# Kernel tuning notes

Hardware: AMD Instinct MI355X
Metric: run time of the kernel (lower is better)

## Reference

```python
import numpy as np
import jax, jax.numpy as jnp
from jax import lax

D_MODEL = 2048
BATCH = 4
SEQ = 2048
DEPTH = 1

MEM_LEN = 256
NSA_HEADS = 16
NSA_GROUPS = 4
NSA_REP = NSA_HEADS // NSA_GROUPS
NSA_DK = 128
NSA_DV = 128
CMP_LEN = 32
CMP_STRIDE = 16
CMP_HIDDEN = 1024
SEL_LEN = 64
SEL_TOPK = 16
WIN = 512
WIN_QB = 128
SEL_QB = 32
RET_HEADS = 8
RET_DK = 128
RET_DV = 256
RET_CHUNK = 128
ROPE_BASE = 10000.0
X_HEADS = 4
X_DH = 128
D_FF = 4 * D_MODEL
EPS = 1e-6
NEG = -1e30
NSA_Q = NSA_HEADS * NSA_DK
NSA_KW = NSA_GROUPS * NSA_DK
NSA_VW = NSA_GROUPS * NSA_DV
NSA_GATE = NSA_HEADS * 3
RET_QK = RET_HEADS * RET_DK
RET_V = RET_HEADS * RET_DV
IN_SIZES = (NSA_Q, NSA_KW, NSA_VW, NSA_KW, NSA_VW, NSA_KW, NSA_VW, NSA_GATE,
            RET_QK, RET_QK, RET_V, RET_V, D_MODEL, D_MODEL)
IN_WIDTH = sum(IN_SIZES)


def rmsnorm(x, w):
    xf = x.astype(jnp.float32)
    y = xf * lax.rsqrt(jnp.mean(xf * xf, axis=-1, keepdims=True) + EPS)
    return (y * w.astype(jnp.float32)).astype(x.dtype)


def masked_softmax(s, mask):
    p = jax.nn.softmax(jnp.where(mask, s, NEG), axis=-1)
    return p * mask


def split_in(z):
    offs = np.cumsum(np.array(IN_SIZES))[:-1]
    return jnp.split(z, offs, axis=-1)


def nsa_compress(k, pe, w1, w2):
    B, T, G, d = k.shape
    n_cmp = (T - CMP_LEN) // CMP_STRIDE + 1
    idx = np.arange(n_cmp)[:, None] * CMP_STRIDE + np.arange(CMP_LEN)[None, :]
    blk = k[:, idx] + pe[None, None, :, None, :]
    blk = blk.transpose(0, 1, 3, 2, 4).reshape(B, n_cmp, G, CMP_LEN * d)
    return jax.nn.silu(blk @ w1) @ w2


def cmp_attention(q, kc, vc):
    T, n_cmp = q.shape[1], kc.shape[1]
    s = jnp.einsum('btgrd,bcgd->bgrtc', q, kc).astype(jnp.float32) * (NSA_DK ** -0.5)
    t = jnp.arange(T)
    end = jnp.arange(n_cmp) * CMP_STRIDE + CMP_LEN - 1
    mask = end[None, :] <= t[:, None]
    p = masked_softmax(s, mask)
    o = jnp.einsum('bgrtc,bcgd->btgrd', p.astype(vc.dtype), vc)
    return o, p


def select_blocks(p_cmp, T):
    n_cmp = p_cmp.shape[-1]
    n_sel = T // SEL_LEN
    cs = np.arange(n_cmp) * CMP_STRIDE
    js = np.arange(n_sel) * SEL_LEN
    ov = ((cs[:, None] < js[None, :] + SEL_LEN) & (cs[:, None] + CMP_LEN > js[None, :])).astype(np.float32)
    imp = jnp.einsum('bgrtc,cj->bgtj', p_cmp, jnp.asarray(ov))
    t = jnp.arange(T)
    cur = t // SEL_LEN
    j = jnp.arange(n_sel)
    forced = (j[None, :] == 0) | (j[None, :] == cur[:, None]) | (j[None, :] == cur[:, None] - 1)
    future = j[None, :] > cur[:, None]
    imp = jnp.where(forced, jnp.inf, jnp.where(future, -jnp.inf, imp))
    _, idx = lax.top_k(imp, min(SEL_TOPK, n_sel))
    return idx


def sel_attention(q, ks, vs, idx):
    B, T, G, R, d = q.shape
    dv = vs.shape[-1]
    n_sel = T // SEL_LEN
    n = idx.shape[-1]
    kb = ks.reshape(B, n_sel, SEL_LEN, G, d).transpose(0, 3, 1, 2, 4).reshape(B * G, n_sel, SEL_LEN, d)
    vb = vs.reshape(B, n_sel, SEL_LEN, G, dv).transpose(0, 3, 1, 2, 4).reshape(B * G, n_sel, SEL_LEN, dv)
    nq = T // SEL_QB
    qx = q.reshape(B, nq, SEL_QB, G, R, d).transpose(1, 0, 2, 3, 4, 5)
    ix = idx.reshape(B * G, nq, SEL_QB, n).transpose(1, 0, 2, 3)
    gather = jax.vmap(lambda tab, ii: tab[ii])

    def one(args):
        qb, ib, start = args
        kg = gather(kb, ib).reshape(B, G, SEL_QB, n * SEL_LEN, d)
        vg = gather(vb, ib).reshape(B, G, SEL_QB, n * SEL_LEN, dv)
        s = jnp.einsum('bqgrd,bgqkd->bgrqk', qb, kg).astype(jnp.float32) * (NSA_DK ** -0.5)
        tq = start + jnp.arange(SEL_QB)
        tk = (ib.reshape(B, G, SEL_QB, n)[..., None] * SEL_LEN + jnp.arange(SEL_LEN)).reshape(B, G, SEL_QB, n * SEL_LEN)
        mask = (tk <= tq[None, None, :, None])[:, :, None]
        p = masked_softmax(s, mask)
        return jnp.einsum('bgrqk,bgqkd->bqgrd', p.astype(vg.dtype), vg)

    o = lax.map(one, (qx, ix, jnp.arange(nq) * SEL_QB))
    return o.transpose(1, 0, 2, 3, 4, 5).reshape(B, T, G, R, dv)


def win_attention(q, kw, vw):
    B, T, G, R, d = q.shape
    nb = T // WIN_QB
    P = WIN // WIN_QB

    def band(x):
        xp = jnp.pad(x, ((0, 0), (WIN, 0), (0, 0), (0, 0))).reshape(B, nb + P, WIN_QB, G, x.shape[-1])
        return jnp.concatenate([xp[:, j:j + nb] for j in range(P + 1)], axis=2)

    kb, vb = band(kw), band(vw)
    qb = q.reshape(B, nb, WIN_QB, G, R, d)
    s = jnp.einsum('bnqgrd,bnkgd->bgrnqk', qb, kb).astype(jnp.float32) * (NSA_DK ** -0.5)
    blk = jnp.arange(nb)[:, None] * WIN_QB
    tq = blk + jnp.arange(WIN_QB)[None, :]
    tk = blk - WIN + jnp.arange((P + 1) * WIN_QB)[None, :]
    diff = tq[:, :, None] - tk[:, None, :]
    mask = (diff >= 0) & (diff < WIN) & (tk[:, None, :] >= 0)
    p = masked_softmax(s, mask)
    o = jnp.einsum('bgrnqk,bnkgd->bnqgrd', p.astype(vb.dtype), vb)
    return o.reshape(B, T, G, R, vw.shape[-1])


def rotary(x):
    T, d = x.shape[1], x.shape[-1]
    inv = ROPE_BASE ** (-jnp.arange(0, d, 2, dtype=jnp.float32) / d)
    ang = jnp.arange(T, dtype=jnp.float32)[:, None] * inv[None, :]
    cos, sin = jnp.cos(ang)[None, :, None, :], jnp.sin(ang)[None, :, None, :]
    xf = x.astype(jnp.float32)
    x1, x2 = xf[..., 0::2], xf[..., 1::2]
    return jnp.stack([x1 * cos - x2 * sin, x1 * sin + x2 * cos], axis=-1).reshape(xf.shape)


def retention(q, k, v, gn_w):
    B, T, H, dk = q.shape
    dv = v.shape[-1]
    C = RET_CHUNK
    nc = T // C
    qf = rotary(q)
    kf = rotary(k) * (dk ** -0.5)
    log_g = jnp.log1p(-jnp.exp2(-5.0 - jnp.arange(H, dtype=jnp.float32)))
    i = jnp.arange(C, dtype=jnp.float32)
    rel = i[:, None] - i[None, :]
    decay = jnp.where(rel >= 0, jnp.exp(log_g[:, None, None] * jnp.maximum(rel, 0.0)), 0.0)
    qc = qf.reshape(B, nc, C, H, dk)
    kc = kf.reshape(B, nc, C, H, dk)
    vc = v.astype(jnp.float32).reshape(B, nc, C, H, dv)
    s = jnp.einsum('bnchd,bnmhd->bhncm', qc, kc) * decay[:, None]
    o_intra = jnp.einsum('bhncm,bnmhe->bnche', s, vc)
    w_k = jnp.exp(log_g[:, None] * (C - 1 - i)[None, :])
    kv = jnp.einsum('bnmhd,bnmhe,hm->nbhde', kc, vc, w_k)
    g_chunk = jnp.exp(log_g * C)

    def step(state, kv_n):
        return state * g_chunk[None, :, None, None] + kv_n, state

    _, prev = lax.scan(step, jnp.zeros((B, H, dk, dv), jnp.float32), kv)
    w_q = jnp.exp(log_g[:, None] * (i + 1.0)[None, :])
    o_inter = jnp.einsum('bnchd,nbhde->bnche', qc, prev) * w_q.T[None, None, :, :, None]
    o = (o_intra + o_inter).reshape(B, T, H, dv)
    mu = jnp.mean(o, axis=-1, keepdims=True)
    var = jnp.mean(jnp.square(o - mu), axis=-1, keepdims=True)
    o = ((o - mu) * lax.rsqrt(var + EPS)).reshape(B, T, H * dv) * gn_w.astype(jnp.float32)
    return o.astype(v.dtype)


def hybrid_layer(h, mem, attn_norm_w, w_in, cmp_pe_k, cmp_w1_k, cmp_w2_k, cmp_pe_v, cmp_w1_v, cmp_w2_v,
                 w_a, ret_gn_w, w_b, w_out, x_norm_w, mem_norm_w, wq_x, wk_x, wv_x, wo_x,
                 mlp_norm_w, w_up, w_down):
    B, T, _ = h.shape
    G, R = NSA_GROUPS, NSA_REP
    n = rmsnorm(h, attn_norm_w)
    (q_n, k_c, v_c, k_s, v_s, k_w, v_w, g_nsa,
     q_r, k_r, v_r, g_r, gate_a, gate_b) = split_in(n @ w_in)
    q_n = q_n.reshape(B, T, G, R, NSA_DK)
    kv = lambda a, d: a.reshape(B, T, G, d)
    kc = nsa_compress(kv(k_c, NSA_DK), cmp_pe_k, cmp_w1_k, cmp_w2_k)
    vc = nsa_compress(kv(v_c, NSA_DV), cmp_pe_v, cmp_w1_v, cmp_w2_v)
    o_cmp, p_cmp = cmp_attention(q_n, kc, vc)
    idx = select_blocks(p_cmp, T)
    o_sel = sel_attention(q_n, kv(k_s, NSA_DK), kv(v_s, NSA_DV), idx)
    o_win = win_attention(q_n, kv(k_w, NSA_DK), kv(v_w, NSA_DV))
    g3 = jax.nn.sigmoid(g_nsa).reshape(B, T, G, R, 3)
    o_nsa = (g3[..., 0:1] * o_cmp + g3[..., 1:2] * o_sel + g3[..., 2:3] * o_win).reshape(B, T, NSA_HEADS * NSA_DV)
    o_ret = retention(q_r.reshape(B, T, RET_HEADS, RET_DK), k_r.reshape(B, T, RET_HEADS, RET_DK),
                      v_r.reshape(B, T, RET_HEADS, RET_DV), ret_gn_w)
    o_ret = jax.nn.silu(g_r) * o_ret
    merged = jax.nn.sigmoid(gate_a) * (o_nsa @ w_a) + jax.nn.sigmoid(gate_b) * (o_ret @ w_b)
    h = h + merged @ w_out
    nx = rmsnorm(h, x_norm_w)
    m = rmsnorm(mem, mem_norm_w)
    qx = (nx @ wq_x).reshape(B, T, X_HEADS, X_DH)
    kx = (m @ wk_x).reshape(B, m.shape[1], X_HEADS, X_DH)
    vx = (m @ wv_x).reshape(B, m.shape[1], X_HEADS, X_DH)
    sx = jnp.einsum('bthd,bmhd->bhtm', qx, kx).astype(jnp.float32) * (X_DH ** -0.5)
    px = jax.nn.softmax(sx, axis=-1).astype(vx.dtype)
    ox = jnp.einsum('bhtm,bmhd->bthd', px, vx).reshape(B, T, X_HEADS * X_DH)
    h = h + ox @ wo_x
    nm = rmsnorm(h, mlp_norm_w)
    h = h + jnp.square(jax.nn.relu(nm @ w_up)) @ w_down
    return h


def setup_inputs(seed: int = 0) -> dict:
    key = jax.random.key(seed)
    ks = iter(jax.random.split(key, 32))
    L = DEPTH
    f32 = jnp.float32

    def w(shape, fan_in):
        return jax.random.normal(next(ks), shape, f32) * (fan_in ** -0.5)

    def gain(shape):
        return 1.0 + 0.1 * jax.random.normal(next(ks), shape, f32)

    return {
        "x": jax.random.normal(next(ks), (BATCH, SEQ, D_MODEL), f32),
        "mem": jax.random.normal(next(ks), (BATCH, MEM_LEN, D_MODEL), f32),
        "attn_norm_w": gain((L, D_MODEL)),
        "w_in": w((L, D_MODEL, IN_WIDTH), D_MODEL),
        "cmp_pe_k": 0.02 * jax.random.normal(next(ks), (L, CMP_LEN, NSA_DK), f32),
        "cmp_w1_k": w((L, CMP_LEN * NSA_DK, CMP_HIDDEN), CMP_LEN * NSA_DK),
        "cmp_w2_k": w((L, CMP_HIDDEN, NSA_DK), CMP_HIDDEN),
        "cmp_pe_v": 0.02 * jax.random.normal(next(ks), (L, CMP_LEN, NSA_DV), f32),
        "cmp_w1_v": w((L, CMP_LEN * NSA_DV, CMP_HIDDEN), CMP_LEN * NSA_DV),
        "cmp_w2_v": w((L, CMP_HIDDEN, NSA_DV), CMP_HIDDEN),
        "w_a": w((L, NSA_HEADS * NSA_DV, D_MODEL), NSA_HEADS * NSA_DV),
        "ret_gn_w": gain((L, RET_V)),
        "w_b": w((L, RET_V, D_MODEL), RET_V),
        "w_out": w((L, D_MODEL, D_MODEL), D_MODEL),
        "x_norm_w": gain((L, D_MODEL)),
        "mem_norm_w": gain((L, D_MODEL)),
        "wq_x": w((L, D_MODEL, X_HEADS * X_DH), D_MODEL),
        "wk_x": w((L, D_MODEL, X_HEADS * X_DH), D_MODEL),
        "wv_x": w((L, D_MODEL, X_HEADS * X_DH), D_MODEL),
        "wo_x": w((L, X_HEADS * X_DH, D_MODEL), X_HEADS * X_DH),
# ... rest of the reference not shown
```

## Files before the change

### kernel.hip

```cpp
#include <hip/hip_runtime.h>
#include <hip/hip_cooperative_groups.h>
#include <cstdio>
namespace cg = cooperative_groups;

#ifndef ONE_LAUNCH
#define ONE_LAUNCH 1
#endif

#define DI __device__ __forceinline__
typedef unsigned short bfr;
using bf16x8 = __attribute__((ext_vector_type(8))) short;
using s16x4 = __attribute__((ext_vector_type(4))) short;
using f32x16 = __attribute__((ext_vector_type(16))) float;
using u32x4 = __attribute__((ext_vector_type(4))) unsigned;
#define MFMA(a, b, c) __builtin_amdgcn_mfma_f32_32x32x16_bf16((a), (b), (c), 0, 0, 0)

constexpr int DM = 2048, SEQ = 2048, NTOK = 8192;
constexpr int ZS = 15488;
constexpr int ZC_Q = 0, ZC_KC = 2048, ZC_VC = 2560, ZC_KS = 3072, ZC_VS = 3584, ZC_KW = 4096, ZC_VW = 4608,
              ZC_QR = 5120, ZC_KR = 6144, ZC_VR = 7168, ZC_GR = 9216, ZC_GA = 11264, ZC_GB = 13312, ZC_GN = 15360;
constexpr int NPHASE = 16;

constexpr int ZSP = 15616;
constexpr size_t SZ_WINT = (size_t)ZSP * 2048 * 2;
// ... 459 lines not shown
  u32x4 w;
  w[0] = pack2(v0[0], v0[1]); w[1] = pack2(v0[2], v0[3]); w[2] = pack2(v1[0], v1[1]); w[3] = pack2(v1[2], v1[3]);
  *(u32x4*)p = w;
}

DI void epi8_resid(const f32x4 (&acc)[2][2][4][2], int m0, int n0, int wr, int wc, int fr, int fq, const float* hsrc, float* hdst, bfr* hb, float* rowss) {
#pragma unroll
  for (int ai = 0; ai < 2; ++ai)
#pragma unroll
    for (int m = 0; m < 4; ++m) {
      const int row = m0 + ai * 128 + wr * 64 + m * 16 + fr;
      float ss = 0.f;
#pragma unroll
      for (int bj = 0; bj < 2; ++bj) {
        const int n = n0 + bj * 128 + wc * 32 + 8 * fq;
        const float* sp = hsrc + (size_t)row * 2048 + n;
        const f32x4 x0 = *(const f32x4*)sp, x1 = *(const f32x4*)(sp + 4);
        const f32x4 y0 = x0 + acc[ai][bj][m][0], y1 = x1 + acc[ai][bj][m][1];
        float* dp = hdst + (size_t)row * 2048 + n;
        *(f32x4*)dp = y0; *(f32x4*)(dp + 4) = y1;
        st_bf8(hb + (size_t)row * 2048 + n, y0, y1);
        ss += y0[0] * y0[0] + y0[1] * y0[1] + y0[2] * y0[2] + y0[3] * y0[3] + y1[0] * y1[0] + y1[1] * y1[1] + y1[2] * y1[2] + y1[3] * y1[3];
      }
      ss += __shfl_xor(ss, 16);
      ss += __shfl_xor(ss, 32);
      if (fq == 0) atomicAdd(rowss + row, ss);
    }
}
enum { MODE_WIN = 0, MODE_SEL = 1, MODE_X = 2, MODE_RET = 3 };
constexpr int KP = 136;

template <int MODE>
DI void attn_item(const Params& p, int item, char* smem, const int tid) {
  constexpr int VP = 136;
  bfr* Ks = (bfr*)smem;
  bfr* Vs = Ks + 64 * KP;
  const int w = tid >> 6, lane = tid & 63, r = lane & 31, h = lane >> 5;
  bfr* Qw = Vs + 64 * VP + w * 32 * KP;
  char* ws = p.ws;
  const bfr* z = (const bfr*)(ws + OFF_Z);

  int b, t0, tq0, jlo, jhi, head = 0, grp = 0, vh = 0;
  const bfr *qbase, *kbase, *vbase;
  int ldq, ldk;
  unsigned selm = 0, umask = 0xffffffffu;
  if (MODE == MODE_WIN) {
    const int tb = item >> 4, bg = item & 15;
    b = bg >> 2; grp = bg & 3; t0 = tb * 64; tq0 = t0 + 32 * (w >> 2); head = grp * 4 + (w & 3);
    qbase = z + (size_t)(b * SEQ + tq0) * ZS + ZC_Q + head * 128; ldq = ZS;
    kbase = z + (size_t)(b * SEQ) * ZS + ZC_KW + grp * 128;
    vbase = z + (size_t)(b * SEQ) * ZS + ZC_VW + grp * 128;
    ldk = ZS;
    jlo = (t0 - 511 > 0 ? t0 - 511 : 0) >> 6;
    jhi = tb;
  } else if (MODE == MODE_SEL) {
    const int tb = 31 - (item >> 4), bg = item & 15;
    b = bg >> 2; grp = bg & 3; t0 = tb * 64; tq0 = t0 + 32 * (w >> 2); head = grp * 4 + (w & 3);
    qbase = z + (size_t)(b * SEQ + tq0) * ZS + ZC_Q + head * 128; ldq = ZS;
    kbase = z + (size_t)(b * SEQ) * ZS + ZC_KS + grp * 128;
    vbase = z + (size_t)(b * SEQ) * ZS + ZC_VS + grp * 128;
    ldk = ZS;
    jlo = 0;
    jhi = tb;
    const unsigned* sm = (const unsigned*)(ws + OFF_SELM) + (b * 4 + grp) * SEQ;
    selm = sm[tq0 + r];
    unsigned u = sm[t0 + lane];
#pragma unroll
    for (int o = 32; o > 0; o >>= 1) u |= (unsigned)__shfl_xor((int)u, o);
    umask = (unsigned)__builtin_amdgcn_readfirstlane((int)u);
    umask &= (jhi >= 31) ? 0xffffffffu : ((1u << (jhi + 1)) - 1u);
  } else if (MODE == MODE_X) {
    const int tb = item >> 4, bh = item & 15;
    b = bh >> 2; head = bh & 3; t0 = tb * 256; tq0 = t0 + 32 * w;
    qbase = (const bfr*)(ws + OFF_QX) + (size_t)(b * SEQ + tq0) * 512 + head * 128; ldq = 512;
    kbase = (const bfr*)(ws + OFF_KX) + (size_t)(b * 256) * 512 + head * 128;
    vbase = (const bfr*)(ws + OFF_VX) + (size_t)(b * 256) * 512 + head * 128;
    ldk = 512;
    jlo = 0; jhi = 3;
  } else {
    const int tb = 7 - (item >> 6), rest = item & 63;
    b = rest >> 4; head = (rest >> 1) & 7; vh = rest & 1; t0 = tb * 256; tq0 = t0 + 32 * w;
    qbase = z + (size_t)(b * SEQ + tq0) * ZS + ZC_QR + head * 128; ldq = ZS;
    kbase = z + (size_t)(b * SEQ) * ZS + ZC_KR + head * 128;
    vbase = z + (size_t)(b * SEQ) * ZS + ZC_VR + head * 256 + vh * 128;
    ldk = ZS;
    jlo = 4 * tb; jhi = 4 * tb + 3;
  }
  const int tq = tq0 + r;

  f32x16 o[4];
#pragma unroll
  for (int dt = 0; dt < 4; ++dt)
#pragma unroll
    for (int i = 0; i < 16; ++i) o[dt][i] = 0.f;
  float m_run = -INFINITY, l_run = 0.f;
  float lg = 0.f;
  float rf[16];
  if (MODE == MODE_RET) {
    lg = log1pf(-exp2f(-5.f - (float)head)) * 1.4426950408889634f;
#pragma unroll
    for (int i = 0; i < 16; ++i) rf[i] = __builtin_amdgcn_exp2f(-lg * (float)crow(i, h));
  }

  u32x4 kreg[2], vreg[2];
  auto gload = [&](int j) {
    const int k0 = j * 64;
#pragma unroll
    for (int i = 0; i < 2; ++i) {
      const int c = tid + 512 * i, row = c >> 4, cc = c & 15;
      kreg[i] = *(const u32x4*)(kbase + (size_t)(k0 + row) * ldk + cc * 8);
      vreg[i] = *(const u32x4*)(vbase + (size_t)(k0 + row) * ldk + cc * 8);
    }
  };
  auto swrite = [&]() {
#pragma unroll
    for (int i = 0; i < 2; ++i) {
      const int c = tid + 512 * i, row = c >> 4, cc = c & 15;
      *(u32x4*)(Ks + row * KP + cc * 8) = kreg[i];
      *(u32x4*)(Vs + row * VP + cc * 8) = vreg[i];
    }
  };
  auto next_j = [&](int j) -> int {
    if (MODE == MODE_SEL) {
      const unsigned rem = (j >= 31) ? 0u : (umask & ~((2u << j) - 1u));
      return rem ? (__builtin_ctz(rem)) : 64;
    }
    return j + 1;
  };
  int j = jlo;
  if (MODE == MODE_SEL) j = __builtin_ctz(umask);
  gload(j);
  __syncthreads();
  {
    u32x4 qreg[8];
#pragma unroll
    for (int i = 0; i < 8; ++i) {
      const int c = lane + 64 * i, row = c >> 4, cc = c & 15;
      qreg[i] = *(const u32x4*)(qbase + (size_t)row * ldq + cc * 8);
    }
#pragma unroll
    for (int i = 0; i < 8; ++i) {
      const int c = lane + 64 * i, row = c >> 4, cc = c & 15;
      *(u32x4*)(Qw + row * KP + cc * 8) = qreg[i];
    }
  }
  const float csc = 0.08838834764831845f * 1.4426950408889634f;
  const int q4 = (lane & 15) >> 2, p4 = lane & 3, blk = (lane >> 4) & 1;
  if (MODE == MODE_RET) {
    const int c = t0 >> 8;
    if (c > 0) {
      bfr* Sb = Vs + 64 * VP + 8 * 32 * KP;
      const float* kvb = (const float*)(ws + OFF_RKV) + (size_t)((b * 8 + head) * 7) * (128 * 256) + vh * 128;
      const float g256 = __builtin_amdgcn_exp2f(lg * 256.f);
#pragma unroll 2
      for (int i = 0; i < 8; ++i) {
        const int e4 = tid + 512 * i, d = e4 >> 5, ec = (e4 & 31) * 4;
        f32x4 sum = {0.f, 0.f, 0.f, 0.f};
        float fac = 1.f;
        for (int jj = c - 1; jj >= 0; --jj) {
          const f32x4 kv = *(const f32x4*)(kvb + (size_t)jj * (128 * 256) + d * 256 + ec);
          sum += kv * fac;
          fac *= g256;
        }
        st_bf4(Sb + d * KP + ec, sum[0], sum[1], sum[2], sum[3]);
      }
      __syncthreads();
#pragma unroll
      for (int s = 0; s < 8; ++s) {
        const bf16x8 qf = *(const bf16x8*)(Qw + r * KP + 16 * s + 8 * h);
#pragma unroll
        for (int dt = 0; dt < 4; ++dt) {
          const bfr* sp = Sb + (16 * s + 8 * h + q4) * KP + 32 * dt + 16 * blk + 4 * p4;
          const s16x4 lo = tr_read(sp);
          const s16x4 hi = tr_read(sp + 4 * KP);
          const bf16x8 sf = __builtin_shufflevector(lo, hi, 0, 1, 2, 3, 4, 5, 6, 7);
          o[dt] = MFMA(sf, qf, o[dt]);
        }
      }
      const float fq_ = __builtin_amdgcn_exp2f(lg * (float)(tq - t0 + 1));
#pragma unroll
      for (int dt = 0; dt < 4; ++dt)
#pragma unroll
        for (int i = 0; i < 16; ++i) o[dt][i] *= fq_;
    }
  }
  bool first = true;
#pragma unroll 1
  while (j <= jhi) {
    if (!first) __syncthreads();
    first = false;
    swrite();
    __syncthreads();
    const int jn = next_j(j);
    if (jn <= jhi) gload(jn);
    const int k0 = j * 64;
    if (MODE == MODE_RET && k0 > tq0 + 31) { j = jn; continue; }
    bf16x8 pf[2][2];
    if (MODE == MODE_RET) {
#pragma unroll
      for (int sub = 0; sub < 2; ++sub) {
        f32x16 sx;
#pragma unroll
        for (int i = 0; i < 16; ++i) sx[i] = 0.f;
#pragma unroll
        for (int s = 0; s < 8; ++s) {
          const bf16x8 kf = *(const bf16x8*)(Ks + (32 * sub + r) * KP + 16 * s + 8 * h);
          const bf16x8 qf = *(const bf16x8*)(Qw + r * KP + 16 * s + 8 * h);
          sx = MFMA(kf, qf, sx);
        }
        {
          const int dq = tq - (k0 + 32 * sub);
          const float cf = __builtin_amdgcn_exp2f(lg * (float)dq);
#pragma unroll
          for (int i = 0; i < 16; ++i) sx[i] = (crow(i, h) <= dq) ? sx[i] * (cf * rf[i]) : 0.f;
        }
        pf[sub][0] = pack8(sx, 0);
        pf[sub][1] = pack8(sx, 1);
      }
    } else {
      f32x16 s0, s1;
#pragma unroll
      for (int i = 0; i < 16; ++i) { s0[i] = 0.f; s1[i] = 0.f; }
#pragma unroll
      for (int s = 0; s < 8; ++s) {
        const bf16x8 k0f = *(const bf16x8*)(Ks + r * KP + 16 * s + 8 * h);
        const bf16x8 k1f = *(const bf16x8*)(Ks + (32 + r) * KP + 16 * s + 8 * h);
        const bf16x8 qf = *(const bf16x8*)(Qw + r * KP + 16 * s + 8 * h);
        s0 = MFMA(k0f, qf, s0);
        s1 = MFMA(k1f, qf, s1);
      }
      bool need_mask = false;
      if (MODE == MODE_WIN) need_mask = (k0 + 63 > tq0) || (k0 < tq0 + 31 - 511);
      if (MODE == MODE_SEL) need_mask = (k0 + 63 > tq0);
      const bool lanesel = (MODE == MODE_SEL) ? ((selm >> j) & 1u) : true;
      float mx = -INFINITY;
      if (need_mask) {
#pragma unroll
        for (int i = 0; i < 16; ++i) {
          const int tk0 = k0 + crow(i, h), tk1 = tk0 + 32;
          bool ok0 = true, ok1 = true;
          if (MODE == MODE_WIN) { ok0 = (tk0 <= tq) && (tq - tk0 < 512); ok1 = (tk1 <= tq) && (tq - tk1 < 512); }
          if (MODE == MODE_SEL) { ok0 = lanesel && (tk0 <= tq); ok1 = lanesel && (tk1 <= tq); }
          s0[i] = ok0 ? s0[i] * csc : -INFINITY;
          s1[i] = ok1 ? s1[i] * csc : -INFINITY;
          mx = fmaxf(mx, fmaxf(s0[i], s1[i]));
        }
      } else {
#pragma unroll
        for (int i = 0; i < 16; ++i) {
          s0[i] = lanesel ? s0[i] * csc : -INFINITY;
          s1[i] = lanesel ? s1[i] * csc : -INFINITY;
          mx = fmaxf(mx, fmaxf(s0[i], s1[i]));
        }
      }
      mx = fmaxf(mx, __shfl_xor(mx, 32));
      const float mnew = fmaxf(m_run, mx);
      const float muse = (mnew == -INFINITY) ? 0.f : mnew;
      const float alpha = __builtin_amdgcn_exp2f(m_run - muse);
      float ls = 0.f;
#pragma unroll
      for (int i = 0; i < 16; ++i) {
        s0[i] = __builtin_amdgcn_exp2f(s0[i] - muse);
        s1[i] = __builtin_amdgcn_exp2f(s1[i] - muse);
        ls += s0[i] + s1[i];
      }
      ls += __shfl_xor(ls, 32);
      l_run = l_run * alpha + ls;
      m_run = mnew;
      if (__builtin_amdgcn_ballot_w64(alpha != 1.f) != 0) {
#pragma unroll
        for (int dt = 0; dt < 4; ++dt)
#pragma unroll
          for (int i = 0; i < 16; ++i) o[dt][i] *= alpha;
      }
      pf[0][0] = pack8(s0, 0); pf[0][1] = pack8(s0, 1);
      pf[1][0] = pack8(s1, 0); pf[1][1] = pack8(s1, 1);
    }
#pragma unroll
    for (int dt = 0; dt < 4; ++dt)
#pragma unroll
      for (int sub = 0; sub < 2; ++sub)
#pragma unroll
        for (int st = 0; st < 2; ++st) {
          const int key0 = 32 * sub + 16 * st + 4 * h;
          const bfr* vp = Vs + (key0 + q4) * VP + 32 * dt + 16 * blk + 4 * p4;
          const s16x4 lo = tr_read(vp);
          const s16x4 hi = tr_read(vp + 8 * VP);
          const bf16x8 vf = __builtin_shufflevector(lo, hi, 0, 1, 2, 3, 4, 5, 6, 7);
          o[dt] = MFMA(vf, pf[sub][st], o[dt]);
        }
    j = jn;
  }

  if (MODE == MODE_SEL && p.dbg) return;
  const size_t mrow = (size_t)(b * SEQ + tq);
  if (MODE == MODE_WIN || MODE == MODE_SEL) {
    const float inv = (l_run > 0.f) ? 1.f / l_run : 0.f;
    const float gate = bflo(z[mrow * ZS + ZC_GN + head * 3 + (MODE == MODE_WIN ? 2 : 1)]);
    bfr* orow = (bfr*)(ws + OFF_ONSA) + mrow * 2048 + head * 128;
    const float sc = inv * gate;
#pragma unroll
    for (int dt = 0; dt < 4; ++dt)
#pragma unroll
      for (int g = 0; g < 4; ++g) {
        bfr* dst = orow + 32 * dt + 8 * g + 4 * h;
        float a = o[dt][4 * g] * sc, bb = o[dt][4 * g + 1] * sc, c = o[dt][4 * g + 2] * sc, d = o[dt][4 * g + 3] * sc;
        if (MODE == MODE_SEL) {
          const uint2 old = *(const uint2*)dst;
          a += bflo(old.x); bb += bfhi(old.x); c += bflo(old.y); d += bfhi(old.y);
        }
        st_bf4(dst, a, bb, c, d);
      }
  } else if (MODE == MODE_X) {
    const float inv = 1.f / l_run;
    bfr* orow = (bfr*)(ws + OFF_OX) + mrow * 512 + head * 128;
#pragma unroll
    for (int dt = 0; dt < 4; ++dt)
// ... 155 lines not shown
  const bfr* qrow = z + (size_t)(b * SEQ + tq) * ZS + ZC_Q + head * 128;
  const bfr* kc = (const bfr*)(ws + OFF_KCVC) + (size_t)((b * 4 + grp) * 128) * 128;
  const bfr* vc = kc + (size_t)2048 * 128;
  bf16x8 qf[8];
#pragma unroll
  for (int s = 0; s < 8; ++s) qf[s] = *(const bf16x8*)(qrow + 16 * s + 8 * h);
  u32x4 reg[4];
#pragma unroll
  for (int i = 0; i < 4; ++i) {
    const int c = tid + 512 * i, row = c >> 4, cc = c & 15;
    reg[i] = *(const u32x4*)(kc + row * 128 + cc * 8);
  }
  __syncthreads();
#pragma unroll
  for (int i = 0; i < 4; ++i) {
    const int c = tid + 512 * i, row = c >> 4, cc = c & 15;
    *(u32x4*)(Ks + row * KP + cc * 8) = reg[i];
  }
  __syncthreads();
  f32x16 s[4];
#pragma unroll
  for (int kt = 0; kt < 4; ++kt) {
#pragma unroll
    for (int i = 0; i < 16; ++i) s[kt][i] = 0.f;
#pragma unroll
    for (int ss = 0; ss < 8; ++ss) {
      const bf16x8 kf = *(const bf16x8*)(Ks + (32 * kt + r) * KP + 16 * ss + 8 * h);
      s[kt] = MFMA(kf, qf[ss], s[kt]);
    }
  }
  const float csc = 0.08838834764831845f * 1.4426950408889634f;
  float mx = -INFINITY;
#pragma unroll
  for (int kt = 0; kt < 4; ++kt)
#pragma unroll
    for (int i = 0; i < 16; ++i) {
      const int c = 32 * kt + crow(i, h);
      const bool ok = (c * 16 + 31 <= tq) && (c < 127);
      s[kt][i] = ok ? s[kt][i] * csc : -INFINITY;
      mx = fmaxf(mx, s[kt][i]);
    }
  mx = fmaxf(mx, __shfl_xor(mx, 32));
  const float muse = (mx == -INFINITY) ? 0.f : mx;
  float ls = 0.f;
#pragma unroll
  for (int kt = 0; kt < 4; ++kt)
#pragma unroll
    for (int i = 0; i < 16; ++i) {
      s[kt][i] = __builtin_amdgcn_exp2f(s[kt][i] - muse);
      ls += s[kt][i];
    }
  ls += __shfl_xor(ls, 32);
  const float inv = (ls > 0.f) ? 1.f / ls : 0.f;
#pragma unroll
  for (int kt = 0; kt < 4; ++kt)
#pragma unroll
    for (int i = 0; i < 16; ++i) s[kt][i] *= inv;
  float plast[16];
#pragma unroll
  for (int kt = 0; kt < 4; ++kt)
#pragma unroll
    for (int g = 0; g < 4; ++g) plast[kt * 4 + g] = __shfl_xor(s[kt][4 * g + 3], 32);
#pragma unroll
  for (int kt = 0; kt < 4; ++kt)
#pragma unroll
    for (int g = 0; g < 4; ++g) {
      const int slot = kt * 4 + g;
      const float sum4 = s[kt][4 * g] + s[kt][4 * g + 1] + s[kt][4 * g + 2] + s[kt][4 * g + 3];
      const float prevl = (slot > 0) ? plast[slot > 0 ? slot - 1 : 0] : 0.f;
      const float add = h ? plast[slot] : prevl;
      impw[(hw * 64 + ti) * 32 + 8 * kt + 2 * g + h] = sum4 + add;
    }
  bf16x8 pf[4][2];
#pragma unroll
  for (int kt = 0; kt < 4; ++kt) { pf[kt][0] = pack8(s[kt], 0); pf[kt][1] = pack8(s[kt], 1); }
#pragma unroll
  for (int i = 0; i < 4; ++i) {
    const int c = tid + 512 * i, row = c >> 4, cc = c & 15;
    reg[i] = *(const u32x4*)(vc + row * 128 + cc * 8);
  }
  __syncthreads();
#pragma unroll
  for (int i = 0; i < 4; ++i) {
    const int c = tid + 512 * i, row = c >> 4, cc = c & 15;
    *(u32x4*)(Ks + row * KP + cc * 8) = reg[i];
  }
  __syncthreads();
  f32x16 o[4];
#pragma unroll
  for (int dt = 0; dt < 4; ++dt)
#pragma unroll
    for (int i = 0; i < 16; ++i) o[dt][i] = 0.f;
  const int q4 = (lane & 15) >> 2, p4 = lane & 3, blk = (lane >> 4) & 1;
#pragma unroll
  for (int dt = 0; dt < 4; ++dt)
#pragma unroll
    for (int kt = 0; kt < 4; ++kt)
#pragma unroll
      for (int st = 0; st < 2; ++st) {
        const int key0 = 32 * kt + 16 * st + 4 * h;
        const bfr* vp = Ks + (key0 + q4) * KP + 32 * dt + 16 * blk + 4 * p4;
        const s16x4 lo = tr_read(vp);
        const s16x4 hi = tr_read(vp + 8 * KP);
        const bf16x8 vf = __builtin_shufflevector(lo, hi, 0, 1, 2, 3, 4, 5, 6, 7);
        o[dt] = MFMA(vf, pf[kt][st], o[dt]);
      }
  {
    const size_t mrow = (size_t)(b * SEQ + tq);
    const float gate = bflo(z[mrow * ZS + ZC_GN + head * 3 + 0]);
    bfr* orow = (bfr*)(ws + OFF_ONSA) + mrow * 2048 + head * 128;
#pragma unroll
    for (int dt = 0; dt < 4; ++dt)
#pragma unroll
      for (int g = 0; g < 4; ++g) {
        bfr* dst = orow + 32 * dt + 8 * g + 4 * h;
        const uint2 old = *(const uint2*)dst;
        st_bf4(dst, o[dt][4 * g] * gate + bflo(old.x), o[dt][4 * g + 1] * gate + bfhi(old.x),
               o[dt][4 * g + 2] * gate + bflo(old.y), o[dt][4 * g + 3] * gate + bfhi(old.y));
      }
  }
  {
    const int i = tid >> 3, jg = tid & 7;
    const int cur = (t0 + i) >> 6;
    float vm[4];
#pragma unroll
    for (int e = 0; e < 4; ++e) {
      const int jme = 4 * jg + e;
      const float a = impw[(0 * 64 + i) * 32 + jme] + impw[(1 * 64 + i) * 32 + jme] + impw[(2 * 64 + i) * 32 + jme] + impw[(3 * 64 + i) * 32 + jme];
      const bool forced = (jme == 0) || (jme == cur) || (jme == cur - 1);
      vm[e] = forced ? INFINITY : ((jme > cur) ? -INFINITY : a);
    }
#pragma unroll
    for (int e = 0; e < 4; ++e) impw[i * 32 + 4 * jg + e] = vm[e];
    __syncthreads();
    int rank[4] = {0, 0, 0, 0};
#pragma unroll 4
    for (int k = 0; k < 32; ++k) {
      const float vk = impw[i * 32 + k];
#pragma unroll
      for (int e = 0; e < 4; ++e) rank[e] += (vk > vm[e] || (vk == vm[e] && k < 4 * jg + e)) ? 1 : 0;
    }
    unsigned bits = 0;
#pragma unroll
    for (int e = 0; e < 4; ++e)
      if (rank[e] < 16 && 4 * jg + e <= cur) bits |= 1u << (4 * jg + e);
    bits |= (unsigned)__shfl_xor((int)bits, 1);
    bits |= (unsigned)__shfl_xor((int)bits, 2);
    bits |= (unsigned)__shfl_xor((int)bits, 4);
    if (jg == 0) ((unsigned*)(ws + OFF_SELM))[(b * 4 + grp) * SEQ + t0 + i] = bits;
  }
  __syncthreads();
}

DI int grab(unsigned* ctr, int* slot, const int tid) {
  __syncthreads();
  if (tid == 0) *slot = (int)atomicAdd(ctr, 1u);
  __syncthreads();
  return *slot;
}

DI void run_phase(const Params& p0, int ph, char* smem, int* slot, const int wave_s, const int rep) {
  char* ws = p0.ws;
  asm volatile("" : "+s"(ws));
  Params p = p0;
  p.ws = ws;
  p.dbg = rep;
  const int G = gridDim.x;
  int bid = blockIdx.x;
  int tid = wave_s * 64 + (int)__builtin_amdgcn_mbcnt_hi(~0u, __builtin_amdgcn_mbcnt_lo(~0u, 0u));
  asm volatile("" : "+s"(bid));
  asm volatile("" : "+v"(tid));
  bfr* z = (bfr*)(ws + OFF_Z);
  unsigned* ctr = (unsigned*)(ws + OFF_CTR) + rep * 8;
  switch (ph) {
    case 0: {
      if (bid == 0 && tid < 64) ((unsigned*)(ws + OFF_CTR))[tid] = 0u;
      if (bid < (2 * NTOK) / NTHR) ((float*)(ws + OFF_ROWSS))[bid * NTHR + tid] = 0.f;
      int tot = 0;
      for (int j = 0; j < 3; ++j) tot += tjob_tiles(j);
      const int n_norm = 1024 + 128, n_rope = 256;
      tr_run(p, 0, bid, G, tot, (float*)smem, tid);
      for (int it = tot + bid; it < tot + n_norm + n_rope; it += G) {
        if (it < tot + n_norm) {
          const int row = (it - tot) * 8 + (tid >> 6);
          if (row < NTOK) rmsnorm_row(p.x + (size_t)row * 2048, p.attn_norm_w, (bfr*)(ws + OFF_N) + (size_t)row * 2048, nullptr, tid);
          else rmsnorm_row(p.mem + (size_t)(row - NTOK) * 2048, p.mem_norm_w, (bfr*)(ws + OFF_MN) + (size_t)(row - NTOK) * 2048, nullptr, tid);
        } else {
          const int e = (it - tot - n_norm) * 512 + tid;
          const int t = e >> 6, i = e & 63;
          const float ang = (float)t * ROPE_INV[i];
          const float kk = rintf(ang * 0.15915494309189535f);
          float rr = fmaf(-kk, 6.2831854820251465f, ang);
          rr = fmaf(-kk, -1.7484555e-7f, rr);
          const float fr = rr * 0.15915494309189535f;
          ((float2*)(ws + OFF_ROPE))[e] = make_float2(__builtin_amdgcn_cosf(fr), __builtin_amdgcn_sinf(fr));
        }
      }
    } break;
    case 1: {
      {
        bfr* zcb = (bfr*)(ws + OFF_ZC);
        const float* rope = (const float*)(ws + OFF_ROPE);
        gemm8_phase(smem, (const bfr*)(ws + OFF_N), (const bfr*)(ws + OFF_WINT), 2048, 32 * 61, G, bid, tid,
          [&](const f32x4 (&acc)[2][2][4][2], int m0, int n0, int wr, int wc, int fr, int fq) {
            if (n0 < ZC_KC || (n0 >= ZC_KS && n0 < ZC_QR) || (n0 >= ZC_VR && n0 < ZC_GR)) {
              epi8_foreach(acc, m0, n0, wr, wc, fr, fq, [&](int m, int n, const f32x4& v0, const f32x4& v1) { st_bf8(z + (size_t)m * ZS + n, v0, v1); });
            } else if (n0 < ZC_KS) {
              const float* pe = (n0 < ZC_VC) ? p.pe_k : p.pe_v;
              epi8_foreach(acc, m0, n0, wr, wc, fr, fq, [&](int m, int n, const f32x4& v0, const f32x4& v1) {
                const int t = m & 2047, dd = n & 127;
                const float* pl = pe + (t & 15) * 128 + dd;
                const float* ph_ = pl + 16 * 128;
                const f32x4 l0 = *(const f32x4*)pl, l1 = *(const f32x4*)(pl + 4), h0 = *(const f32x4*)ph_, h1 = *(const f32x4*)(ph_ + 4);
                bfr* d = zcb + (size_t)m * 2048 + (n - ZC_KC);
                st_bf8(d, v0 + l0, v1 + l1);
                st_bf8(d + 1024, v0 + h0, v1 + h1);
              });
            } else if (n0 < ZC_VR) {
              const float sc = (n0 >= ZC_KR) ? 0.08838834764831845f : 1.f;
              epi8_foreach(acc, m0, n0, wr, wc, fr, fq, [&](int m, int n, const f32x4& v0, const f32x4& v1) {
                const int t = m & 2047, i0 = (n & 127) >> 1;
                const float* rp = rope + (size_t)(t * 64 + i0) * 2;
                const f32x4 c01 = *(const f32x4*)rp, c23 = *(const f32x4*)(rp + 4);
                f32x4 a0, a1;
                a0[0] = (v0[0] * c01[0] - v0[1] * c01[1]) * sc; a0[1] = (v0[0] * c01[1] + v0[1] * c01[0]) * sc;
                a0[2] = (v0[2] * c01[2] - v0[3] * c01[3]) * sc; a0[3] = (v0[2] * c01[3] + v0[3] * c01[2]) * sc;
                a1[0] = (v1[0] * c23[0] - v1[1] * c23[1]) * sc; a1[1] = (v1[0] * c23[1] + v1[1] * c23[0]) * sc;
                a1[2] = (v1[2] * c23[2] - v1[3] * c23[3]) * sc; a1[3] = (v1[2] * c23[3] + v1[3] * c23[2]) * sc;
                st_bf8(z + (size_t)m * ZS + n, a0, a1);
              });
            } else if (n0 < ZC_GA) {
              epi8_foreach(acc, m0, n0, wr, wc, fr, fq, [&](int m, int n, const f32x4& v0, const f32x4& v1) {
                f32x4 a0, a1;
#pragma unroll
                for (int j = 0; j < 4; ++j) { a0[j] = v0[j] * sigmoidf_(v0[j]); a1[j] = v1[j] * sigmoidf_(v1[j]); }
                st_bf8(z + (size_t)m * ZS + n, a0, a1);
              });
            } else {
              epi8_foreach(acc, m0, n0, wr, wc, fr, fq, [&](int m, int n, const f32x4& v0, const f32x4& v1) {
                if (n >= ZS) return;
                f32x4 a0, a1;
#pragma unroll
                for (int j = 0; j < 4; ++j) { a0[j] = sigmoidf_(v0[j]); a1[j] = sigmoidf_(v1[j]); }
                st_bf8(z + (size_t)m * ZS + n, a0, a1);
              });
            }
          });
      }
      {
        const int nunits = 32 * 61;
        const int nlong = (nunits % G == 0) ? 0 : nunits % G;
        const int nshort = G - nlong;
        const int sb_ = bid - nlong;
        if (sb_ >= 0) {
          for (int u = sb_; u < 32; u += nshort) {
            f32x16 acc[1][4];
            acc_zero<1>(acc);
            const int which = u >> 4, mt = (u & 15) >> 2, nt = u & 3;
            const int m0 = mt * 256, n0 = nt * 128;
            PlainPtr af{(const bfr*)(ws + OFF_MN) + (size_t)m0 * 2048, 2048};
            PlainPtr bf{(const bfr*)(ws + (which ? OFF_WVT : OFF_WKT)) + (size_t)n0 * 2048, 2048};
            gemm_main<1>(acc, af, bf, 32, smem, tid);
            bfr* dstb = (bfr*)(ws + (which ? OFF_VX : OFF_KX));
            gemm_epi<1>(acc, m0, n0, tid, [&](int m, int n, float a, float b, float c, float d) { st_bf4(dstb + (size_t)m * 512 + n, a, b, c, d); });
          }
          int tot2 = 0;
          for (int j = 3; j < 12; ++j) tot2 += tjob_tiles(j);
          tr_run(p, 3, sb_, nshort, tot2, (float*)smem, tid);
        }
      }
    } break;
    case 2: {
      for (int it = grab(ctr + 0, slot, tid); it < 64; it = grab(ctr + 0, slot, tid)) {
        const int which = it >> 5, mt = (it & 31) >> 2, nt = it & 3;
        const int m0 = mt * 256, n0 = nt * 256;
        f32x16 acc[2][4];
        acc_zero<2>(acc);
        struct GatherA {
          const bfr* base; int m0;
          DI int rowoff(int row) const {
            const int R = m0 + row;
            const int bb = R >> 9, g = (R >> 7) & 3;
            int c = R & 127; c = c > 126 ? 126 : c;
            return (bb * SEQ + c * 16) * 2048 + g * 128;
          }
          DI int koff(int kk) const { const int l = kk >> 7; return l * 2048 + ((l >> 4) << 10) + (kk & 127); }
        };
        GatherA af{(const bfr*)(ws + OFF_ZC) + which * 512, m0};
        PlainPtr bf{(const bfr*)(ws + OFF_W1T) + (size_t)which * 1024 * 4096 + (size_t)n0 * 4096, 4096};
        gemm_main<2>(acc, af, bf, 64, smem, tid);
        bfr* hid = (bfr*)(ws + OFF_HIDC) + (size_t)which * 2048 * 1024;
        gemm_epi<2>(acc, m0, n0, tid, [&](int m, int n, float a, float b, float c, float d) {
          st_bf4(hid + (size_t)m * 1024 + n, a * sigmoidf_(a), b * sigmoidf_(b), c * sigmoidf_(c), d * sigmoidf_(d));
        });
      }
      for (int it = grab(ctr + 6, slot, tid); it < 224; it = grab(ctr + 6, slot, tid)) retkv_item(p, it, smem, tid);
      for (int it = grab(ctr + 1, slot, tid); it < 512; it = grab(ctr + 1, slot, tid)) attn_item<MODE_WIN>(p, it, smem, tid);
    } break;
    case 3: {
      for (int it = bid; it < 16; it += G) {
        const int which = it >> 3, mt = it & 7;
        const int m0 = mt * 256;
        f32x16 acc[1][4];
        acc_zero<1>(acc);
        PlainPtr af{(const bfr*)(ws + OFF_HIDC) + (size_t)which * 2048 * 1024 + (size_t)m0 * 1024, 1024};
        PlainPtr bf{(const bfr*)(ws + OFF_W2T) + (size_t)which * 128 * 1024, 1024};
        gemm_main<1>(acc, af, bf, 16, smem, tid);
        bfr* dstb = (bfr*)(ws + OFF_KCVC) + (size_t)which * 2048 * 128;
        gemm_epi<1>(acc, m0, 0, tid, [&](int m, int n, float a, float b, float c, float d) { st_bf4(dstb + (size_t)m * 128 + n, a, b, c, d); });
      }
      for (int it = grab(ctr + 5, slot, tid); it < 512; it = grab(ctr + 5, slot, tid)) attn_item<MODE_RET>(p, it, smem, tid);
    } break;
    case 4: {
      for (int it = bid; it < 512; it += G) cmp_item(p, it, smem, tid);
      for (int it = bid; it < NTOK / 8; it += G) ret_finish_rows4(p, it * 8 + (tid >> 8), tid & 255);
    } break;
    case 5: {
      for (int it = grab(ctr + 2, slot, tid); it < 512; it = grab(ctr + 2, slot, tid)) attn_item<MODE_SEL>(p, it, smem, tid);
    } break;
    case 6: {
      bfr* mg = (bfr*)(ws + OFF_MERGED);
      gemm8_phase(smem, (const bfr*)(ws + OFF_ONSA), (const bfr*)(ws + OFF_WAT), 2048, 32 * 8, G, bid, tid,
        [&](const f32x4 (&acc)[2][2][4][2], int m0, int n0, int wr, int wc, int fr, int fq) {
          epi8_foreach(acc, m0, n0, wr, wc, fr, fq, [&](int m, int n, const f32x4& v0, const f32x4& v1) {
            const u32x4 ga = *(const u32x4*)(z + (size_t)m * ZS + ZC_GA + n);
            f32x4 a0 = {bflo(ga[0]) * v0[0], bfhi(ga[0]) * v0[1], bflo(ga[1]) * v0[2], bfhi(ga[1]) * v0[3]};
            f32x4 a1 = {bflo(ga[2]) * v1[0], bfhi(ga[2]) * v1[1], bflo(ga[3]) * v1[2], bfhi(ga[3]) * v1[3]};
            st_bf8(mg + (size_t)m * 2048 + n, a0, a1);
          });
        });
      gemm8_phase(smem, (const bfr*)(ws + OFF_ORET), (const bfr*)(ws + OFF_WBT), 2048, 32 * 8, G, bid, tid,
        [&](const f32x4 (&acc)[2][2][4][2], int m0, int n0, int wr, int wc, int fr, int fq) {
          epi8_foreach(acc, m0, n0, wr, wc, fr, fq, [&](int m, int n, const f32x4& v0, const f32x4& v1) {
            const u32x4 gb = *(const u32x4*)(z + (size_t)m * ZS + ZC_GB + n);
            bfr* dst = mg + (size_t)m * 2048 + n;
            const u32x4 old = *(const u32x4*)dst;
            f32x4 a0 = {bflo(old[0]) + bflo(gb[0]) * v0[0], bfhi(old[0]) + bfhi(gb[0]) * v0[1], bflo(old[1]) + bflo(gb[1]) * v0[2], bfhi(old[1]) + bfhi(gb[1]) * v0[3]};
            f32x4 a1 = {bflo(old[2]) + bflo(gb[2]) * v1[0], bfhi(old[2]) + bfhi(gb[2]) * v1[1], bflo(old[3]) + bflo(gb[3]) * v1[2], bfhi(old[3]) + bfhi(gb[3]) * v1[3]};
            st_bf8(dst, a0, a1);
          });
        });
    } break;
    case 7: {
      gemm8_phase(smem, (const bfr*)(ws + OFF_MERGED), (const bfr*)(ws + OFF_WOUTT), 2048, 32 * 8, G, bid, tid,
        [&](const f32x4 (&acc)[2][2][4][2], int m0, int n0, int wr, int wc, int fr, int fq) {
          epi8_resid(acc, m0, n0, wr, wc, fr, fq, p.x, (float*)(ws + OFF_H), (bfr*)(ws + OFF_NX), (float*)(ws + OFF_ROWSS));
        });
    } break;
    case 8: case 12: break;
    case 9: {
      const int ng = (G > 128) ? 128 : G;
      if (bid < ng)
      for (int v = bid; v < 32 * 4; v += ng) {
        int mt, nt;
        map_tile32(v, mt, nt);
        const int m0 = mt * 256, n0 = nt * 128;
        f32x16 acc[1][4];
        acc_zero<1>(acc);
        PlainPtr af{(const bfr*)(ws + OFF_NX) + (size_t)m0 * 2048, 2048};
        PlainPtr bf{(const bfr*)(ws + OFF_WQT) + (size_t)n0 * 2048, 2048};
        gemm_main<1>(acc, af, bf, 32, smem, tid);
        bfr* qx = (bfr*)(ws + OFF_QX);
        const float* rss = (const float*)(ws + OFF_ROWSS);
        gemm_epi<1>(acc, m0, n0, tid, [&](int m, int n, float a, float b, float c, float d) {
          const float rs = rsqrtf(rss[m] * (1.f / 2048.f) + 1e-6f);
          st_bf4(qx + (size_t)m * 512 + n, a * rs, b * rs, c * rs, d * rs);
        });
      }
      {
        const int nt12 = tjob_tiles(12);
        for (int c = grab(ctr + 3, slot, tid); c * 8 < nt12; c = grab(ctr + 3, slot, tid))
          tr_run(p, 12, c * 8, 1, (c * 8 + 8 < nt12) ? c * 8 + 8 : nt12, (float*)smem, tid);
      }
    } break;
    case 10: {
      const int ng = (G > 128) ? 128 : G;
      if (bid < ng)
        for (int it = bid; it < 128; it += ng) attn_item<MODE_X>(p, it, smem, tid);
      {
        const int nt13 = tjob_tiles(13);
        for (int c = grab(ctr + 4, slot, tid); c * 8 < nt13; c = grab(ctr + 4, slot, tid))
          tr_run(p, 13, c * 8, 1, (c * 8 + 8 < nt13) ? c * 8 + 8 : nt13, (float*)smem, tid);
      }
    } break;
    case 11: {
      gemm8_phase(smem, (const bfr*)(ws + OFF_OX), (const bfr*)(ws + OFF_WOT), 512, 32 * 8, G, bid, tid,
        [&](const f32x4 (&acc)[2][2][4][2], int m0, int n0, int wr, int wc, int fr, int fq) {
          epi8_resid(acc, m0, n0, wr, wc, fr, fq, (const float*)(ws + OFF_H), (float*)(ws + OFF_H), (bfr*)(ws + OFF_NX), (float*)(ws + OFF_ROWSS) + NTOK);
        });
    } break;
    case 13: {
      bfr* hid = (bfr*)(ws + OFF_HID);
      const float* rss = (const float*)(ws + OFF_ROWSS) + NTOK;
      gemm8_phase(smem, (const bfr*)(ws + OFF_NX), (const bfr*)(ws + OFF_WUPT), 2048, 32 * 32, G, bid, tid,
        [&](const f32x4 (&acc)[2][2][4][2], int m0, int n0, int wr, int wc, int fr, int fq) {
          epi8_foreach(acc, m0, n0, wr, wc, fr, fq, [&](int m, int n, const f32x4& v0, const f32x4& v1) {
            const float rs = rsqrtf(rss[m] * (1.f / 2048.f) + 1e-6f);
            f32x4 a0, a1;
#pragma unroll
            for (int j = 0; j < 4; ++j) { const float t0 = fmaxf(v0[j], 0.f) * rs, t1 = fmaxf(v1[j], 0.f) * rs; a0[j] = t0 * t0; a1[j] = t1 * t1; }
            st_bf8(hid + (size_t)m * 8192 + n, a0, a1);
          });
        });
    } break;
    case 14: {
      const float* hbuf = (const float*)(ws + OFF_H);
      gemm8_phase(smem, (const bfr*)(ws + OFF_HID), (const bfr*)(ws + OFF_WDOWNT), 8192, 32 * 8, G, bid, tid,
        [&](const f32x4 (&acc)[2][2][4][2], int m0, int n0, int wr, int wc, int fr, int fq) {
          epi8_foreach(acc, m0, n0, wr, wc, fr, fq, [&](int m, int n, const f32x4& v0, const f32x4& v1) {
            const float* sp = hbuf + (size_t)m * 2048 + n;
            const f32x4 x0 = *(const f32x4*)sp, x1 = *(const f32x4*)(sp + 4);
            float* dp = p.out + (size_t)m * 2048 + n;
            *(f32x4*)dp = x0 + v0; *(f32x4*)(dp + 4) = x1 + v1;
          });
        });
    } break;
    case 15: {
      for (int it = bid; it < 1024; it += G) {
        const int row = it * 8 + (tid >> 6);
        rmsnorm_row(p.out + (size_t)row * 2048, p.final_norm_w, nullptr, p.out + (size_t)row * 2048, tid);
      }
    } break;
    default: break;
  }
}

#define XB_TMO      128
#define XB_XCNT(j)  (256  + 64 * (j))
#define XB_XSUB(j)  (1280 + 64 * (j))
#define XB_XGEN(j)  (2304 + 64 * (j))
#define XB_TOP      3328
#define XB_TOPGEN   3392
#define XB_SPIN_CAP (1u << 18)
DI unsigned xb_ld(unsigned* p) { return __hip_atomic_load(p, __ATOMIC_RELAXED, __HIP_MEMORY_SCOPE_AGENT); }
DI unsigned xb_add(unsigned* p, unsigned v) { return __hip_atomic_fetch_add(p, v, __ATOMIC_RELAXED, __HIP_MEMORY_SCOPE_AGENT); }
DI unsigned xb_xcc_id() { return (unsigned)__builtin_amdgcn_s_getreg((3 << 11) | 20) & 0xFu; }
#define XB_SPIN(cond, bar) do { unsigned _sp = 0; while (cond) { __builtin_amdgcn_s_sleep(1); \
    if ((++_sp & 255u) == 0u) { if (xb_ld(&(bar)[XB_TMO])) break; if (_sp > XB_SPIN_CAP) { atomicAdd(&(bar)[XB_TMO], 1u); break; } } } } while (0)
typedef __attribute__((address_space(3))) volatile unsigned lds_vu;
struct XcdBarrier { unsigned* bar; unsigned x; lds_vu* st; };
DI lds_vu* xb_words() { __shared__ unsigned xbw[4]; return (lds_vu*)xbw; }
DI XcdBarrier xcd_barrier_post(unsigned* bar, lds_vu* st) {
  XcdBarrier b; b.bar = bar; b.x = xb_xcc_id(); b.st = st;
  if (threadIdx.x == 0) (void)xb_add(&bar[XB_XCNT(b.x)], 1u);
  return b;
}
DI void xcd_barrier_complete(unsigned* bar, unsigned x, unsigned& nloc, unsigned& nx) {
  const unsigned Gt = gridDim.x * gridDim.y * gridDim.z;
  unsigned sum, cnt, mine, sp = 0u;
  for (;;) {
    sum = 0u; cnt = 0u; mine = 0u;
#pragma unroll
    for (unsigned j = 0; j < 16; ++j) { const unsigned c = xb_ld(&bar[XB_XCNT(j)]); sum += c; cnt += (c > 0u) ? 1u : 0u; mine = (j == x) ? c : mine; }
    if (sum == Gt) break;
    __builtin_amdgcn_s_sleep(1);
    if ((++sp & 255u) == 0u) { if (xb_ld(&bar[XB_TMO])) break; if (sp > XB_SPIN_CAP) { atomicAdd(&bar[XB_TMO], 1u); break; } }
  }
  nloc = mine > 0u ? mine : 1u; nx = cnt > 0u ? cnt : 1u;
}
DI void xcd_barrier(unsigned* bar_in, const int wave_s) {
  lds_vu* st_in = xb_words();
  XcdBarrier b; b.bar = bar_in; b.st = st_in; b.x = xb_xcc_id();
  asm volatile("s_waitcnt vmcnt(0)" ::: "memory");
  __syncthreads();
  if (wave_s == 0 && __builtin_amdgcn_mbcnt_hi(~0u, __builtin_amdgcn_mbcnt_lo(~0u, 0u)) == 0u) {
    unsigned* bar = b.bar;
    __builtin_amdgcn_s_waitcnt(0);
    unsigned nloc = b.st[0], nx = b.st[1];
    if (nloc == 0u) { xcd_barrier_complete(bar, b.x, nloc, nx); b.st[0] = nloc; b.st[1] = nx; }
    const unsigned old = xb_add(&bar[XB_XSUB(b.x)], 1u);
    const unsigned gen = old / nloc;
    if (old + 1u == (gen + 1u) * nloc) {
      __builtin_amdgcn_fence(__ATOMIC_RELEASE, "agent");
      asm volatile("s_waitcnt vmcnt(0)" ::: "memory");
      const unsigned og = xb_add(&bar[XB_TOP], 1u);
      const unsigned tg = og / nx;
      if (og + 1u == (tg + 1u) * nx) xb_add(&bar[XB_TOPGEN], 1u);
      else XB_SPIN(xb_ld(&bar[XB_TOPGEN]) == tg, bar);
      __builtin_amdgcn_fence(__ATOMIC_ACQUIRE, "agent");
      xb_add(&bar[XB_XGEN(b.x)], 1u);
      asm volatile("s_waitcnt vmcnt(0)" ::: "memory");
    } else {
      XB_SPIN(xb_ld(&bar[XB_XGEN(b.x)]) == gen, bar);
      __builtin_amdgcn_fence(__ATOMIC_ACQUIRE, "agent");
      asm volatile("s_waitcnt vmcnt(0)" ::: "memory");
    }
  }
  __syncthreads();
}

__global__ void __launch_bounds__(512, 2) mega(Params p) {
  extern __shared__ __attribute__((aligned(1024))) char smem[];
  __shared__ int slot;
  cg::grid_group grid = cg::this_grid();
  const int wave_s = __builtin_amdgcn_readfirstlane((int)(threadIdx.x >> 6));
  if (p.dbg == 12345) grid.sync();
  if (threadIdx.x < 4) xb_words()[threadIdx.x] = 0u;
  __syncthreads();
  (void)xcd_barrier_post((unsigned*)(p.ws + OFF_BAR), xb_words());
  for (int ph = p.ph_lo; ph < p.ph_hi; ++ph) {
    if (ph == 8 || ph == 12) continue;
    run_phase(p, ph, smem, &slot, wave_s, 0);
#ifdef PROBE_PH
    if (ph == PROBE_PH)
      for (int rep = 1; rep <= PROBE_N; ++rep) { xcd_barrier((unsigned*)(p.ws + OFF_BAR), wave_s); run_phase(p, ph, smem, &slot, wave_s, rep); }
#endif
    if (ph + 1 < p.ph_hi) {
      xcd_barrier((unsigned*)(p.ws + OFF_BAR), wave_s);
    }
  }
}

extern "C" void kernel_launch(void* const* d_in, const int* in_sizes, int n_in, void* d_out, int out_size, void* d_ws,
                              size_t ws_size, hipStream_t stream) {
  static int grid_blocks = 0;
  if (!grid_blocks) {
    int dev = 0, cus = 0, per_cu = 0;
    (void)hipGetDevice(&dev);
    (void)hipDeviceGetAttribute(&cus, hipDeviceAttributeMultiprocessorCount, dev);
    (void)hipFuncSetAttribute((const void*)mega, hipFuncAttributeMaxDynamicSharedMemorySize, SMEM_BYTES);
    (void)hipOccupancyMaxActiveBlocksPerMultiprocessor(&per_cu, mega, NTHR, SMEM_BYTES);
    if (per_cu < 1) per_cu = 1;
    if (per_cu > 1) per_cu = 1;
    grid_blocks = cus * per_cu;
    grid_blocks &= ~7;
    if (ws_size < WS_END || n_in != 24) { fprintf(stderr, "kernel_launch: ws %zu < %zu or n_in %d\n", ws_size, (size_t)WS_END, n_in); grid_blocks = -1; }
  }
  if (grid_blocks < 0) return;
  Params p{};
  const float** pp = (const float**)&p;
  for (int i = 0; i < 24; ++i) pp[i] = (const float*)d_in[i];
  p.out = (float*)d_out;
  p.ws = (char*)d_ws;
#if ONE_LAUNCH
  p.ph_lo = 0; p.ph_hi = NPHASE;
  (void)hipMemsetAsync((char*)d_ws + OFF_BAR, 0, BAR_BYTES, stream);
  void* args[] = {&p};
  hipError_t e = hipLaunchCooperativeKernel((void*)mega, dim3(grid_blocks), dim3(NTHR), args, SMEM_BYTES, stream);
  if (e != hipSuccess) fprintf(stderr, "cooperative launch failed: %s (grid %d)\n", hipGetErrorString(e), grid_blocks);
#else
  for (int ph = 0; ph < NPHASE; ++ph) {
    p.ph_lo = ph; p.ph_hi = ph + 1;
    hipLaunchKernelGGL(mega, dim3(grid_blocks), dim3(NTHR), SMEM_BYTES, stream, p);
  }
#endif
}
```

Before: 1.892 ms.

## Split compressor up-GEMM into narrower tiles, batch retention state loads, restructure probe loop

The phase-2 compressor hidden-layer GEMM now runs 128 work items with 256x128 tiles instead of 64 items with 256x256 tiles. That gives the dynamic scheduler finer load balance, at the cost of less B-tile reuse per item. The retention prefix-state accumulation now loads four f32x4 KV entries per chunk iteration in two groups, which raises memory-level parallelism. The grab slot moves to a volatile LDS word, and the probe-repeat loop is folded into one loop that calls run_phase once, which may shrink code size and register pressure.

```diff
diff --git a/kernel.hip b/kernel.hip
--- a/kernel.hip
+++ b/kernel.hip
@@ -635,17 +635,24 @@
       bfr* Sb = Vs + 64 * VP + 8 * 32 * KP;
       const float* kvb = (const float*)(ws + OFF_RKV) + (size_t)((b * 8 + head) * 7) * (128 * 256) + vh * 128;
       const float g256 = __builtin_amdgcn_exp2f(lg * 256.f);
-#pragma unroll 2
-      for (int i = 0; i < 8; ++i) {
-        const int e4 = tid + 512 * i, d = e4 >> 5, ec = (e4 & 31) * 4;
-        f32x4 sum = {0.f, 0.f, 0.f, 0.f};
+#pragma unroll 1
+      for (int g = 0; g < 2; ++g) {
+        f32x4 sum[4];
+#pragma unroll
+        for (int i = 0; i < 4; ++i) sum[i] = (f32x4){0.f, 0.f, 0.f, 0.f};
         float fac = 1.f;
+#pragma unroll 1
         for (int jj = c - 1; jj >= 0; --jj) {
-          const f32x4 kv = *(const f32x4*)(kvb + (size_t)jj * (128 * 256) + d * 256 + ec);
-          sum += kv * fac;
+          const float* kj = kvb + (size_t)jj * (128 * 256);
+          f32x4 kv[4];
+#pragma unroll
+          for (int i = 0; i < 4; ++i) { const int e4 = tid + 512 * (4 * g + i); kv[i] = *(const f32x4*)(kj + (e4 >> 5) * 256 + (e4 & 31) * 4); }
+#pragma unroll
+          for (int i = 0; i < 4; ++i) sum[i] += kv[i] * fac;
           fac *= g256;
         }
-        st_bf4(Sb + d * KP + ec, sum[0], sum[1], sum[2], sum[3]);
+#pragma unroll
+        for (int i = 0; i < 4; ++i) { const int e4 = tid + 512 * (4 * g + i); st_bf4(Sb + (e4 >> 5) * KP + (e4 & 31) * 4, sum[i][0], sum[i][1], sum[i][2], sum[i][3]); }
       }
       __syncthreads();
 #pragma unroll
@@ -1107,11 +1114,14 @@
   __syncthreads();
 }
 
-DI int grab(unsigned* ctr, int* slot, const int tid) {
+typedef __attribute__((address_space(3))) volatile int lds_vi;
+DI lds_vi* grab_word() { __shared__ int gw[4]; return (lds_vi*)gw; }
+DI int grab(unsigned* ctr, int*  , const int tid) {
+  lds_vi* sl = grab_word();
   __syncthreads();
-  if (tid == 0) *slot = (int)atomicAdd(ctr, 1u);
+  if (tid == 0) *sl = (int)atomicAdd(ctr, 1u);
   __syncthreads();
-  return *slot;
+  return *sl;
 }
 
 DI void run_phase(const Params& p0, int ph, char* smem, int* slot, const int wave_s, const int rep) {
@@ -1226,11 +1236,11 @@
       }
     } break;
     case 2: {
-      for (int it = grab(ctr + 0, slot, tid); it < 64; it = grab(ctr + 0, slot, tid)) {
-        const int which = it >> 5, mt = (it & 31) >> 2, nt = it & 3;
-        const int m0 = mt * 256, n0 = nt * 256;
-        f32x16 acc[2][4];
-        acc_zero<2>(acc);
+      for (int it = grab(ctr + 0, slot, tid); it < 128; it = grab(ctr + 0, slot, tid)) {
+        const int which = it >> 6, mt = (it & 63) >> 3, nt = it & 7;
+        const int m0 = mt * 256, n0 = nt * 128;
+        f32x16 acc[1][4];
+        acc_zero<1>(acc);
         struct GatherA {
           const bfr* base; int m0;
           DI int rowoff(int row) const {
@@ -1243,9 +1253,9 @@
         };
         GatherA af{(const bfr*)(ws + OFF_ZC) + which * 512, m0};
         PlainPtr bf{(const bfr*)(ws + OFF_W1T) + (size_t)which * 1024 * 4096 + (size_t)n0 * 4096, 4096};
-        gemm_main<2>(acc, af, bf, 64, smem, tid);
+        gemm_main<1>(acc, af, bf, 64, smem, tid);
         bfr* hid = (bfr*)(ws + OFF_HIDC) + (size_t)which * 2048 * 1024;
-        gemm_epi<2>(acc, m0, n0, tid, [&](int m, int n, float a, float b, float c, float d) {
+        gemm_epi<1>(acc, m0, n0, tid, [&](int m, int n, float a, float b, float c, float d) {
           st_bf4(hid + (size_t)m * 1024 + n, a * sigmoidf_(a), b * sigmoidf_(b), c * sigmoidf_(c), d * sigmoidf_(d));
         });
       }
@@ -1455,13 +1465,14 @@
   (void)xcd_barrier_post((unsigned*)(p.ws + OFF_BAR), xb_words());
   for (int ph = p.ph_lo; ph < p.ph_hi; ++ph) {
     if (ph == 8 || ph == 12) continue;
-    run_phase(p, ph, smem, &slot, wave_s, 0);
+    int nrep = 1;
 #ifdef PROBE_PH
-    if (ph == PROBE_PH)
-      for (int rep = 1; rep <= PROBE_N; ++rep) { xcd_barrier((unsigned*)(p.ws + OFF_BAR), wave_s); run_phase(p, ph, smem, &slot, wave_s, rep); }
+    if (ph == PROBE_PH) nrep = 1 + PROBE_N;
 #endif
-    if (ph + 1 < p.ph_hi) {
-      xcd_barrier((unsigned*)(p.ws + OFF_BAR), wave_s);
+#pragma unroll 1
+    for (int rep = 0; rep < nrep; ++rep) {
+      run_phase(p, ph, smem, &slot, wave_s, rep);
+      if (rep + 1 < nrep || ph + 1 < p.ph_hi) xcd_barrier((unsigned*)(p.ws + OFF_BAR), wave_s);
     }
   }
 }
```

Result: no change. 1.890 ms (-0.1%).
